# Kernel tuning notes

Measured on AMD Instinct MI355X. Metric: run time of the kernel, lower is better.

The kernel has to match this reference:

```python
import jax, jax.numpy as jnp
from jax import lax

D_MODEL = 1024
BATCH = 4
SEQ = 8192
DEPTH = 2
DEC_BATCH = 32
DEC_SEQ = 64
PAST_LEN = 2048

CHUNK = 64
PLE_DIM = 256
FFN_DIM = 2816
SB_HEADS = 8
SB_HEAD_DIM = 64
SB_WIDTH = SB_HEADS * SB_HEAD_DIM
SB_BLOCK = 128
GLA_HEADS = 4
GLA_KEY_DIM = 32
GLA_VAL_DIM = 64
GLA_KEY_WIDTH = GLA_HEADS * GLA_KEY_DIM
GLA_VAL_WIDTH = GLA_HEADS * GLA_VAL_DIM
GLA_GATE_RANK = 16
GLA_GATE_TAU = 16.0
POOL_WINDOWS = (2, 4, 8, 16)
POOL_GROUP_DIM = 64
POOL_WIDTH = len(POOL_WINDOWS) * POOL_GROUP_DIM
POOL_HIST = 15
N_BRANCH = 3
IN_SPLITS = (SB_WIDTH, SB_WIDTH, SB_WIDTH, GLA_KEY_WIDTH, GLA_KEY_WIDTH, GLA_VAL_WIDTH, GLA_GATE_RANK, GLA_VAL_WIDTH, POOL_WIDTH, N_BRANCH * D_MODEL)
IN_WIDTH = sum(IN_SPLITS)
RMS_EPS = 1e-6


def rms_norm(x, g):
    xf = x.astype(jnp.float32)
    y = xf * lax.rsqrt(jnp.mean(xf * xf, axis=-1, keepdims=True) + RMS_EPS)
    return (y * g.astype(jnp.float32)).astype(x.dtype)


def swiglu(x, w_in, w_out):
    a, b = jnp.split(x @ w_in, 2, axis=-1)
    return (jax.nn.silu(a) * b) @ w_out


def stick_breaking(q, k, v, n_past):
    B, T, H, d = q.shape
    qb = min(SB_BLOCK, T)
    nb = T // qb
    scale = SB_HEAD_DIM ** -0.5
    q_blocks = q.reshape(B, nb, qb, H, d).transpose(1, 0, 3, 2, 4)
    pos_blocks = (n_past + jnp.arange(T)).reshape(nb, qb)
    kh = k.transpose(0, 2, 1, 3)
    vh = v.transpose(0, 2, 1, 3)
    k_pos = jnp.arange(k.shape[1])

    def block(args):
        qblk, qpos = args
        z = jnp.einsum('bhqd,bhkd->bhqk', qblk, kh, preferred_element_type=jnp.float32) * scale
        mask = k_pos[None, :] < qpos[:, None]
        log_keep = jnp.where(mask, -jax.nn.softplus(z), 0.0)
        log_w = jax.nn.log_sigmoid(z) + lax.cumsum(log_keep, axis=3, reverse=True) - log_keep
        w = jnp.where(mask, jnp.exp(log_w), 0.0)
        return jnp.einsum('bhqk,bhkd->bhqd', w.astype(vh.dtype), vh)

    out = lax.map(block, (q_blocks, pos_blocks))
    return out.transpose(1, 0, 3, 2, 4).reshape(B, T, H * d)


def gla(q, k, v, log_alpha, s0):
    B, T, H, _ = q.shape
    c = min(CHUNK, T)
    n = T // c

    def chunks(a):
        return a.astype(jnp.float32).reshape(B, n, c, H, a.shape[-1]).transpose(1, 0, 3, 2, 4)

    causal = jnp.tril(jnp.ones((c, c), dtype=bool))

    def step(s, inp):
        qc, kc, vc, gc = inp
        b = jnp.cumsum(gc, axis=2)
        inter = jnp.einsum('bhtd,bhde->bhte', qc * jnp.exp(b), s)
        diff = b[:, :, :, None, :] - b[:, :, None, :, :]
        decay = jnp.exp(jnp.where(causal[:, :, None], diff, -jnp.inf))
        scores = jnp.einsum('bhtd,bhsd,bhtsd->bhts', qc, kc, decay)
        intra = jnp.einsum('bhts,bhse->bhte', scores, vc)
        b_last = b[:, :, -1:, :]
        s_new = jnp.exp(b_last[:, :, 0, :])[..., None] * s + jnp.einsum('bhsd,bhse->bhde', kc * jnp.exp(b_last - b), vc)
        return s_new, inter + intra

    s_fin, o = lax.scan(step, s0.astype(jnp.float32), (chunks(q), chunks(k), chunks(v), chunks(log_alpha)))
    return o.transpose(1, 0, 3, 2, 4).reshape(B, T, H, -1), s_fin


def pool_mixer(u, hist, n_past, pool_w, pool_scale):
    B, T, _ = u.shape
    ext = jnp.concatenate([hist.astype(jnp.float32), u.astype(jnp.float32)], axis=1)
    cs = jnp.concatenate([jnp.zeros((B, 1, POOL_WIDTH), jnp.float32), jnp.cumsum(ext, axis=1)], axis=1)
    pos = n_past + jnp.arange(T)
    uf = u.astype(jnp.float32)
    outs = []
    for gi, w in enumerate(POOL_WINDOWS):
        lo, hi = gi * POOL_GROUP_DIM, (gi + 1) * POOL_GROUP_DIM
        wsum = cs[:, POOL_HIST + 1:, lo:hi] - cs[:, POOL_HIST + 1 - w:POOL_HIST + 1 - w + T, lo:hi]
        cnt = jnp.minimum(w, pos + 1).astype(jnp.float32)[None, :, None]
        outs.append(wsum / cnt - uf[..., lo:hi])
    d = jnp.stack(outs, axis=2)
    y = jnp.einsum('btgc,gcd->btgd', d, pool_w.astype(jnp.float32)).reshape(B, T, POOL_WIDTH)
    y = y * pool_scale.astype(jnp.float32)
    return y.astype(u.dtype), ext[:, -POOL_HIST:]


def token_mixer(h, k_cache, v_cache, s0, pool_hist, w):
    B, T, _ = h.shape
    n_past = k_cache.shape[1]
    proj = h @ w['w_in']
    parts = []
    off = 0
    for size in IN_SPLITS:
        parts.append(proj[..., off:off + size])
        off += size
    q_a, k_a, v_a, q_b, k_b, v_b, r_b, o_b, u_c, gate_logits = parts

    k_a = k_a.reshape(B, T, SB_HEADS, SB_HEAD_DIM).astype(k_cache.dtype)
    v_a = v_a.reshape(B, T, SB_HEADS, SB_HEAD_DIM).astype(v_cache.dtype)
    k_all = jnp.concatenate([k_cache, k_a], axis=1)
    v_all = jnp.concatenate([v_cache, v_a], axis=1)
    y_a = stick_breaking(q_a.reshape(B, T, SB_HEADS, SB_HEAD_DIM), k_all, v_all, n_past).astype(h.dtype)

    log_alpha = jax.nn.log_sigmoid((r_b @ w['gla_w_gate'] + w['gla_b_gate']).astype(jnp.float32)) / GLA_GATE_TAU
    o, s_new = gla(q_b.reshape(B, T, GLA_HEADS, GLA_KEY_DIM) * (GLA_KEY_DIM ** -0.5),
                   k_b.reshape(B, T, GLA_HEADS, GLA_KEY_DIM),
                   v_b.reshape(B, T, GLA_HEADS, GLA_VAL_DIM),
                   log_alpha.reshape(B, T, GLA_HEADS, GLA_KEY_DIM), s0)
    o = rms_norm(o, w['gla_norm'].reshape(GLA_HEADS, GLA_VAL_DIM)).reshape(B, T, GLA_VAL_WIDTH)
    y_b = o.astype(h.dtype) * jax.nn.silu(o_b)

    y_c, pool_new = pool_mixer(u_c, pool_hist, n_past, w['pool_w'], w['pool_scale'])

    gates = jax.nn.sigmoid(gate_logits.astype(jnp.float32)).astype(h.dtype).reshape(B, T, N_BRANCH, D_MODEL)
    merged = (gates[:, :, 0] * (y_a @ w['w_branch_a'])
              + gates[:, :, 1] * (y_b @ w['w_branch_b'])
              + gates[:, :, 2] * (y_c @ w['w_branch_c']))
    return merged @ w['w_out'], k_a, v_a, s_new.astype(s0.dtype), pool_new.astype(pool_hist.dtype)


def run_trunk(x, p, k_cache, v_cache, s_gla, s_pool, weights):
    ks, vs, ss, ps = [], [], [], []
    for i in range(DEPTH):
        w = {name: arr[i] for name, arr in weights.items()}
        x = x + 0.5 * swiglu(rms_norm(x, w['ffn1_norm']), w['ffn1_w_in'], w['ffn1_w_out'])
        mix, k_new, v_new, s_new, pool_new = token_mixer(rms_norm(x, w['mix_norm']), k_cache[i], v_cache[i], s_gla[i], s_pool[i], w)
        x = x + mix
        x = x + 0.5 * swiglu(rms_norm(x, w['ffn2_norm']), w['ffn2_w_in'], w['ffn2_w_out'])
        x = x + jax.nn.sigmoid(rms_norm(x, w['ple_norm']) @ w['ple_w_gate']) * (p[i] @ w['ple_w_proj'])
        ks.append(k_new)
        vs.append(v_new)
        ss.append(s_new)
        ps.append(pool_new)
    return x, jnp.stack(ks), jnp.stack(vs), jnp.stack(ss), jnp.stack(ps)


def setup_inputs(seed: int = 0) -> dict:
    key = jax.random.key(seed)
    ks = jax.random.split(key, 32)

    def normal(k, shape, scale):
        return jax.random.normal(k, shape, jnp.float32) * scale

    return {
        'x_prompt': normal(ks[0], (BATCH, SEQ, D_MODEL), 1.0),
        'x_sample': normal(ks[1], (DEC_BATCH, DEC_SEQ, D_MODEL), 1.0),
        'cache_sb_k': normal(ks[2], (DEPTH, DEC_BATCH, PAST_LEN, SB_HEADS, SB_HEAD_DIM), 1.0),
        'cache_sb_v': normal(ks[3], (DEPTH, DEC_BATCH, PAST_LEN, SB_HEADS, SB_HEAD_DIM), 1.0),
        'state_gla': normal(ks[4], (DEPTH, DEC_BATCH, GLA_HEADS, GLA_KEY_DIM, GLA_VAL_DIM), 1.0),
        'state_pool': normal(ks[5], (DEPTH, DEC_BATCH, POOL_HIST, POOL_WIDTH), 1.0),
        'p_prompt': normal(ks[6], (DEPTH, BATCH, SEQ, PLE_DIM), 1.0),
        'p_sample': normal(ks[7], (DEPTH, DEC_BATCH, DEC_SEQ, PLE_DIM), 1.0),
        'ffn1_norm': 1.0 + normal(ks[8], (DEPTH, D_MODEL), 0.02),
        'ffn1_w_in': normal(ks[9], (DEPTH, D_MODEL, 2 * FFN_DIM), D_MODEL ** -0.5),
        'ffn1_w_out': normal(ks[10], (DEPTH, FFN_DIM, D_MODEL), FFN_DIM ** -0.5),
        'mix_norm': 1.0 + normal(ks[11], (DEPTH, D_MODEL), 0.02),
        'w_in': normal(ks[12], (DEPTH, D_MODEL, IN_WIDTH), D_MODEL ** -0.5),
        'gla_w_gate': normal(ks[13], (DEPTH, GLA_GATE_RANK, GLA_KEY_WIDTH), GLA_GATE_RANK ** -0.5),
        'gla_b_gate': normal(ks[14], (DEPTH, GLA_KEY_WIDTH), 0.01),
        'gla_norm': 1.0 + normal(ks[15], (DEPTH, GLA_VAL_WIDTH), 0.02),
        'pool_w': normal(ks[16], (DEPTH, len(POOL_WINDOWS), POOL_GROUP_DIM, POOL_GROUP_DIM), POOL_GROUP_DIM ** -0.5),
        'pool_scale': 1.0 + normal(ks[17], (DEPTH, POOL_WIDTH), 0.02),
        'w_branch_a': normal(ks[18], (DEPTH, SB_WIDTH, D_MODEL), SB_WIDTH ** -0.5),
        'w_branch_b': normal(ks[19], (DEPTH, GLA_VAL_WIDTH, D_MODEL), GLA_VAL_WIDTH ** -0.5),
        'w_branch_c': normal(ks[20], (DEPTH, POOL_WIDTH, D_MODEL), POOL_WIDTH ** -0.5),
        'w_out': normal(ks[21], (DEPTH, D_MODEL, D_MODEL), D_MODEL ** -0.5),
        'ffn2_norm': 1.0 + normal(ks[22], (DEPTH, D_MODEL), 0.02),
        'ffn2_w_in': normal(ks[23], (DEPTH, D_MODEL, 2 * FFN_DIM), D_MODEL ** -0.5),
        'ffn2_w_out': normal(ks[24], (DEPTH, FFN_DIM, D_MODEL), FFN_DIM ** -0.5),
        'ple_norm': 1.0 + normal(ks[25], (DEPTH, D_MODEL), 0.02),
        'ple_w_gate': normal(ks[26], (DEPTH, D_MODEL, D_MODEL), D_MODEL ** -0.5),
        'ple_w_proj': normal(ks[27], (DEPTH, PLE_DIM, D_MODEL), PLE_DIM ** -0.5),
        'final_norm': 1.0 + normal(ks[28], (D_MODEL,), 0.02),
    }


def reference(x_prompt, x_sample, cache_sb_k, cache_sb_v, state_gla, state_pool, p_prompt, p_sample,
              ffn1_norm, ffn1_w_in, ffn1_w_out, mix_norm, w_in, gla_w_gate, gla_b_gate, gla_norm,
              pool_w, pool_scale, w_branch_a, w_branch_b, w_branch_c, w_out,
              ffn2_norm, ffn2_w_in, ffn2_w_out, ple_norm, ple_w_gate, ple_w_proj, final_norm):
    weights = dict(ffn1_norm=ffn1_norm, ffn1_w_in=ffn1_w_in, ffn1_w_out=ffn1_w_out, mix_norm=mix_norm,
                   w_in=w_in, gla_w_gate=gla_w_gate, gla_b_gate=gla_b_gate, gla_norm=gla_norm,
                   pool_w=pool_w, pool_scale=pool_scale, w_branch_a=w_branch_a, w_branch_b=w_branch_b,
                   w_branch_c=w_branch_c, w_out=w_out, ffn2_norm=ffn2_norm, ffn2_w_in=ffn2_w_in,
                   ffn2_w_out=ffn2_w_out, ple_norm=ple_norm, ple_w_gate=ple_w_gate, ple_w_proj=ple_w_proj)
    b_prompt = x_prompt.shape[0]
    empty_kv = jnp.zeros((DEPTH, b_prompt, 0, SB_HEADS, SB_HEAD_DIM), cache_sb_k.dtype)
    zero_gla = jnp.zeros((DEPTH, b_prompt, GLA_HEADS, GLA_KEY_DIM, GLA_VAL_DIM), state_gla.dtype)
    zero_pool = jnp.zeros((DEPTH, b_prompt, POOL_HIST, POOL_WIDTH), state_pool.dtype)
    h_prompt, sb_k_prompt, sb_v_prompt, gla_state_prompt, pool_state_prompt = run_trunk(
        x_prompt, p_prompt, empty_kv, empty_kv, zero_gla, zero_pool, weights)
    h_sample, sb_k_sample, sb_v_sample, gla_state_sample, pool_state_sample = run_trunk(
# ... rest of the reference not shown
```

## Files before the change

### kernel.hip

```cpp
#include <hip/hip_runtime.h>
#include <hip/hip_cooperative_groups.h>
#include <cstdio>
#include <cstdint>
namespace cg = cooperative_groups;

#ifndef MK_SKIPMASK
#define MK_SKIPMASK 0
#endif
#ifndef MK_NOATTN
#define MK_NOATTN 0
#endif
#ifndef MK_NOGLAOUT
#define MK_NOGLAOUT 0
#endif
#ifndef MK_ONE_LAUNCH
#define MK_ONE_LAUNCH 1
#endif

#define LAS __attribute__((address_space(3)))
typedef unsigned short bf16_t;
typedef short bf16x8 __attribute__((ext_vector_type(8)));
typedef float f32x4 __attribute__((ext_vector_type(4)));
typedef unsigned u32x4 __attribute__((ext_vector_type(4)));
typedef unsigned u32x2 __attribute__((ext_vector_type(2)));
// ... 265 lines not shown
                        else { const u32x4 h4 = __builtin_bit_cast(u32x4, xv[mi][bj][0]); o0 = (f32x4){bflo(h4.x), bfhi(h4.x), bflo(h4.y), bfhi(h4.y)}; o1 = (f32x4){bflo(h4.z), bfhi(h4.z), bflo(h4.w), bfhi(h4.w)}; }
                        const f32x4 x0 = o0 + v0, x1 = o1 + v1;
                        u32x4 w; w.x = pk2(x0[0], x0[1]); w.y = pk2(x0[2], x0[3]); w.z = pk2(x1[0], x1[1]); w.w = pk2(x1[2], x1[3]);
                        *(u32x4*)(xb + off) = w;
                        float ssum = (x0[0] * x0[0] + x0[1] * x0[1]) + (x0[2] * x0[2] + x0[3] * x0[3]) + (x1[0] * x1[0] + x1[1] * x1[1]) + (x1[2] * x1[2] + x1[3] * x1[3]);
                        ssum += __shfl_xor(ssum, 16); ssum += __shfl_xor(ssum, 32);
                        if (fq == 0) ss_out[(size_t)row * 32 + u.pn * 8 + bj * 4 + wc] = ssum;
                    }
                }
                EPI_FENCE();
            }
        }
    }
};
struct EpiBranch {
    const bf16_t* proj; bf16_t* scr; bf16_t* merged; int mode;
    template <int BR>
    __device__ __forceinline__ void run(const f32x4 (&acc)[2][2][4][2], const Unit& u, int wr, int wc, int fr, int fq) const {
        const int row0 = u.pm * 256 + wr * 64 + fr, colb = u.pn * 256 + wc * 32 + 8 * fq;
#pragma unroll
        for (int ai = 0; ai < 2; ++ai) {
            if (!((u.qm >> (2 * ai)) & 3)) continue;
#pragma unroll
            for (int mp = 0; mp < 2; ++mp) {
                u32x4 gt[2][2], sv[2][2];
#pragma unroll
                for (int mi = 0; mi < 2; ++mi)
#pragma unroll
                    for (int bj = 0; bj < 2; ++bj) {
                        const int row = row0 + ai * 128 + (2 * mp + mi) * 16, col = colb + bj * 128; const size_t off = (size_t)row * D + col;
                        if (BR < 3) gt[mi][bj] = *(const u32x4*)(proj + (size_t)row * PW + C_G + BR * 1024 + col);
                        if (BR == 1 || BR == 2) sv[mi][bj] = *(const u32x4*)(scr + off);
                    }
#pragma unroll
                for (int mi = 0; mi < 2; ++mi)
#pragma unroll
                    for (int bj = 0; bj < 2; ++bj) {
                        if (!((u.qm >> (ai * 2 + bj)) & 1)) continue;
                        const int m = 2 * mp + mi, row = row0 + ai * 128 + m * 16, col = colb + bj * 128; const size_t off = (size_t)row * D + col;
                        f32x4 v0 = acc[ai][bj][m][0], v1 = acc[ai][bj][m][1];
                        if (BR < 3) { const u32x4 g4 = gt[mi][bj];
                            v0[0] *= bflo(g4.x); v0[1] *= bfhi(g4.x); v0[2] *= bflo(g4.y); v0[3] *= bfhi(g4.y);
                            v1[0] *= bflo(g4.z); v1[1] *= bfhi(g4.z); v1[2] *= bflo(g4.w); v1[3] *= bfhi(g4.w); }
                        if (BR == 1 || BR == 2) { const u32x4 p4 = sv[mi][bj]; v0[0] += bflo(p4.x); v0[1] += bfhi(p4.x); v0[2] += bflo(p4.y); v0[3] += bfhi(p4.y); v1[0] += bflo(p4.z); v1[1] += bfhi(p4.z); v1[2] += bflo(p4.w); v1[3] += bfhi(p4.w); }
                        { u32x4 w; w.x = pk2(v0[0], v0[1]); w.y = pk2(v0[2], v0[3]); w.z = pk2(v1[0], v1[1]); w.w = pk2(v1[2], v1[3]); *(u32x4*)((BR == 2 ? merged : scr) + off) = w; }
                    }
                EPI_FENCE();
            }
        }
    }
    __device__ __forceinline__ void operator()(const f32x4 (&acc)[2][2][4][2], const Unit& u, int wr, int wc, int fr, int fq, const LAS float* rt) const {
        if (mode == 1) run<3>(acc, u, wr, wc, fr, fq);
        else if (u.kind == 0) run<0>(acc, u, wr, wc, fr, fq);
        else if (u.kind == 1) run<1>(acc, u, wr, wc, fr, fq);
        else run<2>(acc, u, wr, wc, fr, fq);
    }
};

struct Args { const float* in[29]; float* out; unsigned char* ws; int ph_lo, ph_hi; };
constexpr int NPH = 26;
constexpr int LDS_BYTES = 147456;

struct Ctx {
    const float* const* in; float* out; unsigned char* ws; LAS unsigned char* lds; unsigned char* ldsg; int tid, lane, wave, G, bx;
};

enum { MAP_ID = 0, MAP_SWIGLU = 1, MAP_WIN = 2 };
__device__ __forceinline__ int map_col(int mode, int n) {
    if (mode == MAP_ID) return n;
    if (mode == MAP_SWIGLU) { const int p = n >> 8, j = n & 255; return j < 128 ? p * 128 + j : FF + p * 128 + (j - 128); }
    if (n < 2048) return n;
    if (n < 2304) return 2064 + (n - 2048);
    if (n < 2560) return 2320 + (n - 2304);
    if (n < 5632) return 2576 + (n - 2560);
    if (n < 5648) return 2048 + (n - 5632);
    return -1;
}
__device__ __forceinline__ void tconv(const Ctx& c, const float* src, int ldsrc, int K, bf16_t* dst, int lddst, int Nout, int mode, const float* g, int& toff) {
    float* tile = (float*)c.ldsg;
    const int ntn = Nout / 64, ntk = K / 256, nt = ntn * ntk;
    const int first = (c.bx + c.G - (toff % c.G)) % c.G; toff += nt;
    for (int it = first; it < nt; it += c.G) {
        const int tn = it % ntn, tk = it / ntn, n0 = tn * 64, k0 = tk * 256;
        const int nn = c.tid & 63, sc = map_col(mode, n0 + nn), kq = c.tid >> 6;
        float v[32];
#pragma unroll
        for (int i = 0; i < 32; ++i) { const int kk = kq + 8 * i; v[i] = (sc >= 0) ? src[(size_t)(k0 + kk) * ldsrc + sc] : 0.f; }
        if (g) {
#pragma unroll
            for (int i = 0; i < 32; ++i) v[i] *= g[k0 + kq + 8 * i];
        }
#pragma unroll
        for (int i = 0; i < 32; ++i) tile[(kq + 8 * i) * 65 + nn] = v[i];
        __syncthreads();
        { const int n2 = c.tid >> 3, kg = c.tid & 7;
#pragma unroll
          for (int j = 0; j < 4; ++j) { const float* s = tile + (kg * 8 + 64 * j) * 65 + n2;
              u32x4 o; o.x = pk2(s[0], s[65]); o.y = pk2(s[130], s[195]); o.z = pk2(s[260], s[325]); o.w = pk2(s[390], s[455]);
              *(u32x4*)(dst + (size_t)(n0 + n2) * lddst + k0 + kg * 8 + 64 * j) = o; } }
        __syncthreads();
    }
}
__device__ __forceinline__ float wave_sum(float v) {
#pragma unroll
    for (int o = 1; o < 64; o <<= 1) v += __shfl_xor(v, o);
    return v;
}
__device__ __forceinline__ void prologue(const Ctx& c) {
    bf16_t* W = (bf16_t*)(c.ws + WS_W);
    int toff = 0;
    for (int l = 0; l < 2; ++l) {
        bf16_t* Wl = W + (size_t)l * WL_END;
        tconv(c, c.in[9] + (size_t)l * D * 2 * FF, 2 * FF, D, Wl + WL_1IN, D, 2 * FF, MAP_SWIGLU, c.in[8] + l * D, toff);
        tconv(c, c.in[10] + (size_t)l * FF * D, D, FF, Wl + WL_1OUT, FF, D, MAP_ID, nullptr, toff);
        tconv(c, c.in[12] + (size_t)l * D * INW, INW, D, Wl + WL_IN, D, NIN, MAP_WIN, c.in[11] + l * D, toff);
        tconv(c, c.in[18] + (size_t)l * 512 * D, D, 512, Wl + WL_BR, D, D, MAP_ID, nullptr, toff);
        tconv(c, c.in[19] + (size_t)l * 256 * D, D, 256, Wl + WL_BR + 512, D, D, MAP_ID, nullptr, toff);
        tconv(c, c.in[21] + (size_t)l * D * D, D, D, Wl + WL_OUT, D, D, MAP_ID, nullptr, toff);
        tconv(c, c.in[23] + (size_t)l * D * 2 * FF, 2 * FF, D, Wl + WL_2IN, D, 2 * FF, MAP_SWIGLU, c.in[22] + l * D, toff);
        tconv(c, c.in[24] + (size_t)l * FF * D, D, FF, Wl + WL_2OUT, FF, D, MAP_ID, nullptr, toff);
        tconv(c, c.in[26] + (size_t)l * D * D, D, D, Wl + WL_PG, D, D, MAP_ID, c.in[25] + l * D, toff);
        tconv(c, c.in[27] + (size_t)l * 256 * D, D, 256, Wl + WL_PP, 256, D, MAP_ID, nullptr, toff);
        const float* pw = c.in[16] + (size_t)l * 4 * 64 * 64; const float* psc = c.in[17] + l * 256; const float* wc = c.in[20] + (size_t)l * 256 * D;
        for (int idx = c.bx * 512 + c.tid; idx < 256 * 1024; idx += c.G * 512) {
            const int n = idx & 1023, kc = idx >> 10, gq = kc >> 6, cc = kc & 63; float s = 0.f;
            for (int dd = 0; dd < 64; ++dd) s += pw[(gq * 64 + cc) * 64 + dd] * psc[gq * 64 + dd] * wc[(size_t)(gq * 64 + dd) * D + n];
            Wl[WL_BR + (size_t)n * D + 768 + kc] = (bf16_t)f2bf(s);
        }
    }
    bf16_t* xb = (bf16_t*)(c.ws + WS_XB); float* ss0 = (float*)(c.ws + WS_SS);
    for (int row = c.bx * 8 + c.wave; row < M; row += c.G * 8) {
        const float* src = row < MP ? c.in[0] + (size_t)row * D : c.in[1] + (size_t)(row - MP) * D;
        f32x4 v[4]; float s = 0.f;
#pragma unroll
        for (int j = 0; j < 4; ++j) { v[j] = *(const f32x4*)(src + c.lane * 4 + 256 * j); s += (v[j][0] * v[j][0] + v[j][1] * v[j][1]) + (v[j][2] * v[j][2] + v[j][3] * v[j][3]); }
        s = wave_sum(s);
#pragma unroll
        for (int j = 0; j < 4; ++j) { u32x2 w; w.x = pk2(v[j][0], v[j][1]); w.y = pk2(v[j][2], v[j][3]); *(u32x2*)(xb + (size_t)row * D + c.lane * 4 + 256 * j) = w; }
        if (c.lane < 32) ss0[(size_t)row * 32 + c.lane] = c.lane == 0 ? s : 0.f;
    }
    bf16_t* pb = (bf16_t*)(c.ws + WS_PB);
#pragma unroll 4
    for (size_t i4 = (size_t)c.bx * 512 + c.tid; i4 < (size_t)2 * M * 64; i4 += (size_t)c.G * 512) {
        const size_t e = i4 * 4; const int l = (int)(e / ((size_t)M * 256)); const size_t r = e - (size_t)l * M * 256; const int row = (int)(r >> 8), cc = (int)(r & 255);
        const float* src = row < MP ? c.in[6] + ((size_t)l * MP + row) * 256 + cc : c.in[7] + ((size_t)l * 2048 + (row - MP)) * 256 + cc;
        const f32x4 v = *(const f32x4*)src; u32x2 w; w.x = pk2(v[0], v[1]); w.y = pk2(v[2], v[3]); *(u32x2*)(pb + e) = w;
    }
}

__device__ __forceinline__ int next_item(const Ctx& c, int slot) {
    volatile int* sh = (volatile int*)(c.ldsg + 147392);
    __syncthreads();
    if (c.tid == 0) *sh = (int)__hip_atomic_fetch_add((unsigned*)(c.ws + WS_CTL) + 64 * (1 + slot), 1u, __ATOMIC_RELAXED, __HIP_MEMORY_SCOPE_AGENT);
    __syncthreads();
    return *sh;
}
__device__ __forceinline__ void gla_local_unit(const Ctx& c, int l, int g, int h) {
    float* L = (float*)c.ldsg; float* rs = L; float* wg = L + 1024; float* bg = L + 1536; float* la = L + 1600; float* kt = L + 3712; float* vs = L + 5824;
    const bf16_t* proj = (const bf16_t*)(c.ws + WS_BIG); const int m0 = g * 64, tid = c.tid;
    { const int e = tid * 2, row = e >> 4, cc = e & 15; const unsigned w = *(const unsigned*)(proj + (size_t)(m0 + row) * PW + C_RB + cc); rs[e] = bflo(w); rs[e + 1] = bfhi(w); }
    { const int j = tid >> 5, d = tid & 31; wg[tid] = c.in[13][(size_t)(l * 16 + j) * 128 + h * 32 + d]; }
    if (tid < 32) bg[tid] = c.in[14][l * 128 + h * 32 + tid];
    __syncthreads();
#pragma unroll
    for (int i = 0; i < 4; ++i) { const int o = tid + 512 * i, t = o >> 5, d = o & 31; float a = bg[d];
#pragma unroll
        for (int j = 0; j < 16; ++j) a += rs[t * 16 + j] * wg[j * 32 + d];
        la[t * 33 + d] = (fminf(a, 0.f) - flog(1.0f + fexp(-fabsf(a)))) * (1.0f / 16.0f); }
    __syncthreads();
    {
#pragma unroll
        for (int j = 0; j < 4; ++j) { const int d = c.wave * 4 + j; float v = la[c.lane * 33 + d];
#pragma unroll
            for (int o = 1; o < 64; o <<= 1) { const float n = __shfl_up(v, o); if (c.lane >= o) v += n; }
            la[c.lane * 33 + d] = v; }
    }
    __syncthreads();
    float* bws = (float*)(c.ws + WS_B);
#pragma unroll
    for (int i = 0; i < 4; ++i) { const int o = tid + 512 * i, t = o >> 5, d = o & 31; const float b = la[t * 33 + d];
        bws[(size_t)(m0 + t) * 128 + h * 32 + d] = b;
        kt[t * 33 + d] = bf2f(proj[(size_t)(m0 + t) * PW + C_KB + h * 32 + d]) * fexp(-b); }
    { const int t = tid >> 3, e0 = (tid & 7) * 8; const u32x4 w = *(const u32x4*)(proj + (size_t)(m0 + t) * PW + C_VB + h * 64 + e0); float* d = vs + t * 64 + e0;
      d[0] = bflo(w.x); d[1] = bfhi(w.x); d[2] = bflo(w.y); d[3] = bfhi(w.y); d[4] = bflo(w.z); d[5] = bfhi(w.z); d[6] = bflo(w.w); d[7] = bfhi(w.w); }
    __syncthreads();
    { const int d = tid >> 4, e0 = (tid & 15) * 4; f32x4 a = {0.f, 0.f, 0.f, 0.f};
      for (int t = 0; t < 64; ++t) { const float kk = kt[t * 33 + d]; const f32x4 v = *(const f32x4*)(vs + t * 64 + e0); a = a + v * kk; }
      *(f32x4*)((float*)(c.ws + WS_DS) + ((size_t)(g * 4 + h) * 32 + d) * 64 + e0) = a; }
    if (tid < 32) ((float*)(c.ws + WS_DEC))[(size_t)(g * 4 + h) * 32 + tid] = fexp(la[63 * 33 + tid]);
    __syncthreads();
}
__device__ __forceinline__ void pool_unit(const Ctx& c, int l, int g) {
    float* ext = (float*)c.ldsg;
    const bf16_t* proj = (const bf16_t*)(c.ws + WS_BIG); bf16_t* Y = (bf16_t*)(c.ws + WS_Y);
    const int m0 = g * 64, tid = c.tid; const bool samp = g >= 512; const int cidx = samp ? 0 : (g & 127);
#pragma unroll
    for (int it = 0; it < 5; ++it) { const int q = tid + 512 * it;
        if (q < 79 * 32) { const int j = q >> 5, c8 = (q & 31) * 8; float* d = ext + j * 256 + c8;
            if (j >= 15 || cidx > 0) { const u32x4 w = *(const u32x4*)(proj + (size_t)(m0 + j - 15) * PW + C_UC + c8);
                *(f32x4*)d = (f32x4){bflo(w.x), bfhi(w.x), bflo(w.y), bfhi(w.y)}; *(f32x4*)(d + 4) = (f32x4){bflo(w.z), bfhi(w.z), bflo(w.w), bfhi(w.w)}; }
            else if (samp) { const float* sp = c.in[5] + ((size_t)(l * 32 + (g - 512)) * 15 + j) * 256 + c8; *(f32x4*)d = *(const f32x4*)sp; *(f32x4*)(d + 4) = *(const f32x4*)(sp + 4); }
            else { *(f32x4*)d = (f32x4){0.f, 0.f, 0.f, 0.f}; *(f32x4*)(d + 4) = (f32x4){0.f, 0.f, 0.f, 0.f}; } } }
    __syncthreads();
    { const int cc = tid & 255, ts = tid >> 8, gi = cc >> 6, w = 2 << gi;
      for (int i = 0; i < 32; ++i) { const int t = ts * 32 + i; float s = 0.f;
          for (int j = 0; j < w; ++j) s += ext[(15 + t - j) * 256 + cc];
          const int pos = samp ? 2048 + t : cidx * 64 + t; const float cnt = (float)min(w, pos + 1);
          const float dv = s / cnt - ext[(15 + t) * 256 + cc];
          Y[(size_t)(m0 + t) * D + 768 + cc] = (bf16_t)f2bf(dv); } }
    __syncthreads();
}

__device__ __forceinline__ void scan_unit(const Ctx& c, int l, int su) {
    const float* dS = (const float*)(c.ws + WS_DS); const float* dec = (const float*)(c.ws + WS_DEC); float* St = (float*)(c.ws + WS_ST);
    int g0, n, h, idx; float S; float* outp;
    if (su < 64) { const int bh = su >> 2, b = bh >> 2; h = bh & 3; idx = (su & 3) * 512 + c.tid; g0 = b * 128; n = 128; S = 0.f; outp = c.out + O_GP + ((size_t)(l * 4 + b) * 4 + h) * 2048 + idx; }
    else { const int s2 = su - 64, sbh = s2 >> 2, sb = sbh >> 2; h = sbh & 3; idx = (s2 & 3) * 512 + c.tid; g0 = 512 + sb; n = 1; S = c.in[4][((size_t)(l * 32 + sb) * 4 + h) * 2048 + idx]; outp = c.out + O_GS + ((size_t)(l * 32 + sb) * 4 + h) * 2048 + idx; }
    const int d = idx >> 6;
#pragma unroll 8
    for (int cc = 0; cc < n; ++cc) { const size_t gh = (size_t)(g0 + cc) * 4 + h; const float dd = dS[gh * 2048 + idx], de = dec[gh * 32 + d]; St[gh * 2048 + idx] = S; S = de * (S + dd); }
    *outp = S;
}
__device__ __forceinline__ void attn_unit(const Ctx& c, int l, int au) {
    bf16_t* Ks = (bf16_t*)c.ldsg; bf16_t* Vt = (bf16_t*)(c.ldsg + 18432); int* flags = (int*)(c.ldsg + 35840);
    const bf16_t* proj = (const bf16_t*)(c.ws + WS_BIG); bf16_t* Y = (bf16_t*)(c.ws + WS_Y);
    int R0, n_past, qb, hp, sb = 0;
    if (au < 2048) { const int b = au >> 9, rem = au & 511; qb = rem >> 2; hp = rem & 3; R0 = b * 8192; n_past = 0; }
    else { const int a2 = au - 2048; sb = a2 >> 2; hp = a2 & 3; qb = 0; R0 = MP + sb * 64; n_past = 2048; }
    const int tid = c.tid, w = c.wave, lane = c.lane, fr = lane & 15, fq = lane >> 4, hsel = w >> 2, hh = 2 * hp + hsel, qsub = w & 3;
    const int qrow = R0 + qb * 64 + qsub * 16 + fr, qpos = n_past + qb * 64 + qsub * 16 + fr;
    bf16x8 qf[2];
#pragma unroll
    for (int ks = 0; ks < 2; ++ks) qf[ks] = *(const bf16x8*)(proj + (size_t)qrow * PW + C_QA + hh * 64 + 32 * ks + 8 * fq);
    f32x4 O[4];
#pragma unroll
    for (int i = 0; i < 4; ++i) O[i] = (f32x4){0.f, 0.f, 0.f, 0.f};
    float carry = 0.f; bool wdone = false;
    int kt = (n_past + qb * 64) >> 6;
    const int lh = tid >> 8, lj = (tid >> 2) & 63, d0 = (tid & 3) * 16, lhead = 2 * hp + lh;
    for (;;) {
        {
            const int kpos = kt * 64 + lj; unsigned kk[8], vv[8];
            if (kpos < n_past) {
                const size_t o = (((size_t)(l * 32 + sb) * 2048 + kpos) * 512) + lhead * 64 + d0; const float* kp = c.in[2] + o; const float* vp = c.in[3] + o;
#pragma unroll
                for (int i = 0; i < 4; ++i) { const f32x4 a = *(const f32x4*)(kp + 4 * i), b = *(const f32x4*)(vp + 4 * i); kk[2 * i] = pk2(a[0], a[1]); kk[2 * i + 1] = pk2(a[2], a[3]); vv[2 * i] = pk2(b[0], b[1]); vv[2 * i + 1] = pk2(b[2], b[3]); }
            } else {
                const bf16_t* rp = proj + (size_t)(R0 + kpos - n_past) * PW + lhead * 64 + d0;
                const u32x4 a0 = *(const u32x4*)(rp + C_KA), a1 = *(const u32x4*)(rp + C_KA + 8), b0 = *(const u32x4*)(rp + C_VA), b1 = *(const u32x4*)(rp + C_VA + 8);
                kk[0] = a0.x; kk[1] = a0.y; kk[2] = a0.z; kk[3] = a0.w; kk[4] = a1.x; kk[5] = a1.y; kk[6] = a1.z; kk[7] = a1.w;
                vv[0] = b0.x; vv[1] = b0.y; vv[2] = b0.z; vv[3] = b0.w; vv[4] = b1.x; vv[5] = b1.y; vv[6] = b1.z; vv[7] = b1.w;
            }
            bf16_t* kd = Ks + (lh * 64 + lj) * 72 + d0;
            *(u32x4*)kd = (u32x4){kk[0], kk[1], kk[2], kk[3]}; *(u32x4*)(kd + 8) = (u32x4){kk[4], kk[5], kk[6], kk[7]};
#pragma unroll
            for (int i = 0; i < 8; ++i) { Vt[(lh * 64 + d0 + 2 * i) * 68 + lj] = (bf16_t)(vv[i] & 0xffffu); Vt[(lh * 64 + d0 + 2 * i + 1) * 68 + lj] = (bf16_t)(vv[i] >> 16); }
        }
        __syncthreads();
        {
            f32x4 sa[4];
#pragma unroll
            for (int u = 0; u < 4; ++u) { sa[u] = (f32x4){0.f, 0.f, 0.f, 0.f};
#pragma unroll
                for (int ks = 0; ks < 2; ++ks) { const bf16x8 kf = *(const bf16x8*)(Ks + (hsel * 64 + 16 * u + fr) * 72 + 32 * ks + 8 * fq); sa[u] = __builtin_amdgcn_mfma_f32_16x16x32_bf16(kf, qf[ks], sa[u], 0, 0, 0); } }
            float lk[4][4], lw[4][4], ls[4], suf[4], T[4];
#pragma unroll
            for (int u = 0; u < 4; ++u) { ls[u] = 0.f;
#pragma unroll
                for (int i = 0; i < 4; ++i) { const float z = sa[u][i] * 0.125f; const int kpos = kt * 64 + 16 * u + 4 * fq + i; const bool valid = kpos < qpos;
                    const float sp = softplus(z); lk[u][i] = valid ? -sp : 0.f; lw[u][i] = valid ? (z - sp) : -1e30f; ls[u] += lk[u][i]; } }
#pragma unroll
            for (int u = 0; u < 4; ++u) { const float a = __shfl_xor(ls[u], 16), t1 = ls[u] + a, o = __shfl_xor(t1, 32); T[u] = t1 + o; suf[u] = ((fq & 1) ? 0.f : a) + ((fq & 2) ? 0.f : o); }
            float base = carry; float wv[4][4];
#pragma unroll
            for (int u = 3; u >= 0; --u) { float run = base + suf[u];
#pragma unroll
                for (int i = 3; i >= 0; --i) { wv[u][i] = fexp(lw[u][i] + run); run += lk[u][i]; }
                base += T[u]; }
            carry = base;
#pragma unroll
            for (int k2 = 0; k2 < 2; ++k2) {
                u32x4 pw; pw.x = pk2(wv[2 * k2][0], wv[2 * k2][1]); pw.y = pk2(wv[2 * k2][2], wv[2 * k2][3]); pw.z = pk2(wv[2 * k2 + 1][0], wv[2 * k2 + 1][1]); pw.w = pk2(wv[2 * k2 + 1][2], wv[2 * k2 + 1][3]);
                const bf16x8 pf = __builtin_bit_cast(bf16x8, pw);
#pragma unroll
                for (int db = 0; db < 4; ++db) { const bf16_t* vp = Vt + (hsel * 64 + 16 * db + fr) * 68 + 32 * k2 + 4 * fq; const u32x2 lo = *(const u32x2*)vp, hi = *(const u32x2*)(vp + 16);
                    const bf16x8 vf = __builtin_bit_cast(bf16x8, (u32x4){lo.x, lo.y, hi.x, hi.y}); O[db] = __builtin_amdgcn_mfma_f32_16x16x32_bf16(vf, pf, O[db], 0, 0, 0); }
            }
            wdone = __all(carry < -46.f) != 0;
        }
        --kt;
        if (lane == 0) flags[w] = wdone ? 1 : 0;
        __syncthreads();
        int alld = 1;
#pragma unroll
        for (int i = 0; i < 8; ++i) alld &= flags[i];
        if (alld || kt < 0) break;
    }
#pragma unroll
    for (int db = 0; db < 4; ++db) { u32x2 o; o.x = pk2(O[db][0], O[db][1]); o.y = pk2(O[db][2], O[db][3]); *(u32x2*)(Y + (size_t)qrow * D + hh * 64 + 16 * db + 4 * fq) = o; }
    __syncthreads();
}

__device__ __forceinline__ void gla_out_unit(const Ctx& c, int l, int g, int h) {
    float* L = (float*)c.ldsg; float* qs = L; float* ktT = L + 2112; float* vs = L + 4288; float* sc = L + 8640; float* Ss = L + 12800;
    const bf16_t* proj = (const bf16_t*)(c.ws + WS_BIG); bf16_t* Y = (bf16_t*)(c.ws + WS_Y); const float* bws = (const float*)(c.ws + WS_B);
    const int m0 = g * 64, tid = c.tid;
#pragma unroll
    for (int i = 0; i < 4; ++i) { const int o = tid + 512 * i, t = o >> 5, d = o & 31; const float b = bws[(size_t)(m0 + t) * 128 + h * 32 + d];
        const bf16_t* pr = proj + (size_t)(m0 + t) * PW + h * 32 + d;
        qs[t * 33 + d] = bf2f(pr[C_QB]) * 0.17677669529663687f * fexp(b); ktT[d * 68 + t] = bf2f(pr[C_KB]) * fexp(-b);
        Ss[o] = ((const float*)(c.ws + WS_ST))[(size_t)(g * 4 + h) * 2048 + o]; }
    { const int t = tid >> 3, e0 = (tid & 7) * 8; const u32x4 w = *(const u32x4*)(proj + (size_t)(m0 + t) * PW + C_VB + h * 64 + e0); float* d = vs + t * 68 + e0;
      d[0] = bflo(w.x); d[1] = bfhi(w.x); d[2] = bflo(w.y); d[3] = bfhi(w.y); d[4] = bflo(w.z); d[5] = bfhi(w.z); d[6] = bflo(w.w); d[7] = bfhi(w.w); }
    __syncthreads();
    const int t = tid >> 3, g8 = (tid & 7) * 8;
    { float a[8];
#pragma unroll
      for (int j = 0; j < 8; ++j) a[j] = 0.f;
      for (int d = 0; d < 32; ++d) { const float q = qs[t * 33 + d]; const f32x4 k0 = *(const f32x4*)(ktT + d * 68 + g8), k1 = *(const f32x4*)(ktT + d * 68 + g8 + 4);
#pragma unroll
          for (int j = 0; j < 4; ++j) { a[j] += q * k0[j]; a[4 + j] += q * k1[j]; } }
#pragma unroll
      for (int j = 0; j < 8; ++j) sc[t * 65 + g8 + j] = (g8 + j <= t) ? a[j] : 0.f; }
    __syncthreads();
    { float o[8];
#pragma unroll
      for (int j = 0; j < 8; ++j) o[j] = 0.f;
      for (int s = 0; s <= t; ++s) { const float p = sc[t * 65 + s]; const f32x4 v0 = *(const f32x4*)(vs + s * 68 + g8), v1 = *(const f32x4*)(vs + s * 68 + g8 + 4);
#pragma unroll
          for (int j = 0; j < 4; ++j) { o[j] += p * v0[j]; o[4 + j] += p * v1[j]; } }
      for (int d = 0; d < 32; ++d) { const float q = qs[t * 33 + d]; const f32x4 s0 = *(const f32x4*)(Ss + d * 64 + g8), s1 = *(const f32x4*)(Ss + d * 64 + g8 + 4);
#pragma unroll
          for (int j = 0; j < 4; ++j) { o[j] += q * s0[j]; o[4 + j] += q * s1[j]; } }
      float q2 = 0.f;
#pragma unroll
      for (int j = 0; j < 8; ++j) q2 += o[j] * o[j];
      q2 += __shfl_xor(q2, 1); q2 += __shfl_xor(q2, 2); q2 += __shfl_xor(q2, 4);
      const float r = __builtin_amdgcn_rsqf(q2 * (1.0f / 64.0f) + EPS);
      const u32x4 ow = *(const u32x4*)(proj + (size_t)(m0 + t) * PW + C_OB + h * 64 + g8);
      float ob[8] = {bflo(ow.x), bfhi(ow.x), bflo(ow.y), bfhi(ow.y), bflo(ow.z), bfhi(ow.z), bflo(ow.w), bfhi(ow.w)};
      const float* gn = c.in[15] + l * 256 + h * 64 + g8; float y[8];
#pragma unroll
      for (int j = 0; j < 8; ++j) y[j] = o[j] * r * gn[j] * (ob[j] * sigm(ob[j]));
      u32x4 w; w.x = pk2(y[0], y[1]); w.y = pk2(y[2], y[3]); w.z = pk2(y[4], y[5]); w.w = pk2(y[6], y[7]);
      *(u32x4*)(Y + (size_t)(m0 + t) * D + 512 + h * 64 + g8) = w; }
    __syncthreads();
}

__device__ __forceinline__ void grid_bar(unsigned* ctl, unsigned r) {
    asm volatile("s_waitcnt vmcnt(0)" ::: "memory");
    __syncthreads();
    if (threadIdx.x == 0) {
        const unsigned g = blockIdx.x & 7u, G = gridDim.x, nloc = (G - g + 7u) >> 3, ngrp = G < 8u ? G : 8u;
        unsigned* cnt = ctl + 64 * (16 + g); unsigned* gen = ctl + 64 * (24 + g); unsigned* top = ctl + 64 * 32;
        __builtin_amdgcn_fence(__ATOMIC_RELEASE, "agent");
        asm volatile("s_waitcnt vmcnt(0)" ::: "memory");
        const unsigned old = __hip_atomic_fetch_add(cnt, 1u, __ATOMIC_RELAXED, __HIP_MEMORY_SCOPE_AGENT);
        if (old + 1u == r * nloc) {
            __hip_atomic_fetch_add(top, 1u, __ATOMIC_RELAXED, __HIP_MEMORY_SCOPE_AGENT);
            while (__hip_atomic_load(top, __ATOMIC_RELAXED, __HIP_MEMORY_SCOPE_AGENT) < r * ngrp) __builtin_amdgcn_s_sleep(1);
            __hip_atomic_store(gen, r, __ATOMIC_RELAXED, __HIP_MEMORY_SCOPE_AGENT);
        } else {
            while (__hip_atomic_load(gen, __ATOMIC_RELAXED, __HIP_MEMORY_SCOPE_AGENT) < r) __builtin_amdgcn_s_sleep(1);
        }
        __builtin_amdgcn_fence(__ATOMIC_ACQUIRE, "agent");
        asm volatile("s_waitcnt vmcnt(0)" ::: "memory");
    }
    __syncthreads();
}

__global__ void __launch_bounds__(512, 2) fwd_mega(Args args) {
    extern __shared__ __attribute__((aligned(16))) unsigned char lds[];
    cg::grid_group grid = cg::this_grid();
    Ctx c; c.in = args.in; c.out = args.out; c.ws = args.ws; c.lds = (LAS unsigned char*)lds; c.ldsg = lds;
    c.tid = threadIdx.x; c.lane = c.tid & 63; c.wave = __builtin_amdgcn_readfirstlane(c.tid >> 6); c.G = gridDim.x; c.bx = blockIdx.x;
    for (int ph = args.ph_lo; ph < args.ph_hi; ++ph) {
        { int t_ = threadIdx.x; asm volatile("" : "+v"(t_)); c.tid = t_; c.lane = t_ & 63; c.wave = __builtin_amdgcn_readfirstlane(t_ >> 6); }
        unsigned char* ws = args.ws; float* outp = args.out; asm volatile("" : "+s"(ws), "+s"(outp)); c.ws = ws; c.out = outp;
        bf16_t* xb = (bf16_t*)(ws + WS_XB); bf16_t* big = (bf16_t*)(ws + WS_BIG); bf16_t* Yb = (bf16_t*)(ws + WS_Y); bf16_t* mg = (bf16_t*)(ws + WS_MG);
        float* scr = (float*)(ws + WS_SCR); float* ss0 = (float*)(ws + WS_SS); float* ss1 = ss0 + (size_t)M * 32; float* xw = outp + O_Y;
        if (ph == 0) prologue(c);
        else if (ph == 25) {
            const float* gf = args.in[28];
            for (int row = c.bx * 8 + c.wave; row < M; row += c.G * 8) { const float rs = rstd_of(ss0, row);
#pragma unroll
                for (int j = 0; j < 4; ++j) { const u32x2 h2 = *(const u32x2*)(mg + (size_t)row * D + c.lane * 4 + 256 * j); const f32x4 v = {bflo(h2.x), bfhi(h2.x), bflo(h2.y), bfhi(h2.y)}, gg = *(const f32x4*)(gf + c.lane * 4 + 256 * j);
                    *(f32x4*)(xw + (size_t)row * D + c.lane * 4 + 256 * j) = v * rs * gg; } }
        } else {
            const int l = (ph - 1) / 12, k = (ph - 1) % 12;
            if ((MK_SKIPMASK >> k) & 1) continue;
            const bf16_t* Wl = (const bf16_t*)(ws + WS_W) + (size_t)l * WL_END;
            if (k == 0 || k == 8) {
                pg8::Gemm g{(k == 0 && l > 0) ? mg : xb, Wl + (k == 0 ? WL_1IN : WL_2IN), D, D}; pg8::Sched S;     S.init(M, 2 * FF, c.G, c.bx, 16);
                EpiSwiglu E{big}; pg8::gemm_phase(c.lds, c.tid, g, S, E, ss0);
            } else if (k == 1 || k == 9 || k == 7 || k == 11) {
                pg8::Gemm g; pg8::Sched S; EpiRes E{xb, xb, nullptr, (const bf16_t*)scr, 1.f, 0, nullptr, nullptr}; const float* ssin = nullptr;
                if (k == 1 || k == 9) { g = pg8::Gemm{big, Wl + (k == 1 ? WL_1OUT : WL_2OUT), FF, FF}; S.init(M, D, c.G, c.bx, 44); S.quart = 1; E.alpha = 0.5f; E.ss_out = ss1; if (k == 1) { if (l == 0) { E.xin0 = args.in[0]; E.xin1 = args.in[1]; } else E.xsrc = mg; } }
                else if (k == 7) { g = pg8::Gemm{mg, Wl + WL_OUT, D, D}; S.init(M, D, c.G, c.bx, 16); S.quart = 1; E.ss_out = ss0; }
                else { g = pg8::Gemm{xb, Wl + WL_PG, D, D}; S.init(M, D, c.G, c.bx, 16); S.quart = 1; E.ss_out = ss0; ssin = ss1; E.mode = 1; E.xb = mg; }
                pg8::gemm_phase(c.lds, c.tid, g, S, E, ssin);
            } else if (k == 2) {
                pg8::Gemm g{xb, Wl + WL_IN, D, D}; pg8::Sched S; S.init(M, NIN, c.G, c.bx, 16); S.quart = 1;
                EpiWin E{big, outp, l}; pg8::gemm_phase(c.lds, c.tid, g, S, E, ss1);
            } else if (k == 3) {
                for (int it = next_item(c, l * 3 + 0); it < 2176 + NCH; it = next_item(c, l * 3 + 0)) { if (it < NCH) pool_unit(c, l, it); else gla_local_unit(c, l, (it - NCH) >> 2, (it - NCH) & 3); }
            } else if (k == 4) {
                for (int it = next_item(c, l * 3 + 1); it < 576 + 2176; it = next_item(c, l * 3 + 1)) { if (it < 576) scan_unit(c, l, it); else attn_unit(c, l, it - 576); }
            } else if (k == 5) {
                for (int it = next_item(c, l * 3 + 2); it < 2176; it = next_item(c, l * 3 + 2)) gla_out_unit(c, l, it >> 2, it & 3);
            } else {
                pg8::Gemm g; pg8::Sched S; EpiBranch E{big, (bf16_t*)scr, mg, 0};
                if (k == 6) { g = pg8::Gemm{Yb, Wl + WL_BR, D, D}; S.init(M, D, c.G, c.bx, 8); S.nsub = 3; S.quart = 1; }
                else { g = pg8::Gemm{(const bf16_t*)(ws + WS_PB) + (size_t)l * M * 256, Wl + WL_PP, 256, 256}; S.init(M, D, c.G, c.bx, 4); S.quart = 1; E.mode = 1; }
                pg8::gemm_phase(c.lds, c.tid, g, S, E, nullptr);
            }
        }
        if (ph + 1 < args.ph_hi) { if (args.ph_hi > 4096) grid.sync(); grid_bar((unsigned*)(args.ws + WS_CTL), (unsigned)(ph - args.ph_lo + 1)); }
    }
}

extern "C" void kernel_launch(void* const* d_in, const int* in_sizes, int n_in, void* d_out, int out_size, void* d_ws, size_t ws_size, hipStream_t stream) {
    static int grid = 0;
    if (grid == 0) {
        if (n_in != 29 || ws_size < WS_NEED) { fprintf(stderr, "kernel_launch: unexpected n_in %d / ws %zu\n", n_in, ws_size); grid = -1; return; }
        int dev = 0, cus = 0, per_cu = 0;
        (void)hipGetDevice(&dev); (void)hipDeviceGetAttribute(&cus, hipDeviceAttributeMultiprocessorCount, dev);
        (void)hipFuncSetAttribute((const void*)fwd_mega, hipFuncAttributeMaxDynamicSharedMemorySize, LDS_BYTES);
        (void)hipOccupancyMaxActiveBlocksPerMultiprocessor(&per_cu, (const void*)fwd_mega, 512, LDS_BYTES);
        (void)hipGetLastError();
        if (per_cu < 1) per_cu = 1;
        grid = cus;
    }
    if (grid < 0) return;
    (void)hipMemsetAsync((char*)d_ws + WS_CTL, 0, 16384, stream);
    Args a{};
    for (int i = 0; i < 29; ++i) a.in[i] = (const float*)d_in[i];
    a.out = (float*)d_out; a.ws = (unsigned char*)d_ws;
#if MK_ONE_LAUNCH
    a.ph_lo = 0; a.ph_hi = NPH;
    void* kargs[] = {&a};
    hipError_t e = hipLaunchCooperativeKernel((const void*)fwd_mega, dim3(grid), dim3(512), kargs, LDS_BYTES, stream);
    if (e != hipSuccess) fprintf(stderr, "cooperative launch failed: %s (grid %d)\n", hipGetErrorString(e), grid);
#else
    for (int ph = 0; ph < NPH; ++ph) { a.ph_lo = ph; a.ph_hi = ph + 1; hipLaunchKernelGGL(fwd_mega, dim3(grid), dim3(512), LDS_BYTES, stream, a); }
#endif
}
```

Baseline: 5.255 ms.

## Compute GLA chunk output with bf16 MFMA instead of scalar fp32 loops

Rewrites the gated linear attention per-chunk output unit so that the intra-chunk q·k scores, the score·V product and the q·state contribution all run as 16x16x32 bf16 MFMA instructions. The inputs are staged in LDS as bf16, with V and the state transposed to suit MFMA operands. The RMS normalisation is reduced across waves through a small LDS buffer. This removes the scalar fp32 FMA loops and the triangular per-thread loop, at the cost of bf16 rounding of the scores, the gated q/k and the recurrent state.

```diff
diff --git a/kernel.hip b/kernel.hip
--- a/kernel.hip
+++ b/kernel.hip
@@ -591,48 +591,71 @@
 }
 
 __device__ __forceinline__ void gla_out_unit(const Ctx& c, int l, int g, int h) {
-    float* L = (float*)c.ldsg; float* qs = L; float* ktT = L + 2112; float* vs = L + 4288; float* sc = L + 8640; float* Ss = L + 12800;
+    bf16_t* Qs = (bf16_t*)c.ldsg; bf16_t* Ks = Qs + 2560; bf16_t* Vt = Ks + 2560; bf16_t* ST = Vt + 4608; float* red = (float*)(ST + 2560);
     const bf16_t* proj = (const bf16_t*)(c.ws + WS_BIG); bf16_t* Y = (bf16_t*)(c.ws + WS_Y); const float* bws = (const float*)(c.ws + WS_B);
-    const int m0 = g * 64, tid = c.tid;
-#pragma unroll
-    for (int i = 0; i < 4; ++i) { const int o = tid + 512 * i, t = o >> 5, d = o & 31; const float b = bws[(size_t)(m0 + t) * 128 + h * 32 + d];
-        const bf16_t* pr = proj + (size_t)(m0 + t) * PW + h * 32 + d;
-        qs[t * 33 + d] = bf2f(pr[C_QB]) * 0.17677669529663687f * fexp(b); ktT[d * 68 + t] = bf2f(pr[C_KB]) * fexp(-b);
-        Ss[o] = ((const float*)(c.ws + WS_ST))[(size_t)(g * 4 + h) * 2048 + o]; }
-    { const int t = tid >> 3, e0 = (tid & 7) * 8; const u32x4 w = *(const u32x4*)(proj + (size_t)(m0 + t) * PW + C_VB + h * 64 + e0); float* d = vs + t * 68 + e0;
-      d[0] = bflo(w.x); d[1] = bfhi(w.x); d[2] = bflo(w.y); d[3] = bfhi(w.y); d[4] = bflo(w.z); d[5] = bfhi(w.z); d[6] = bflo(w.w); d[7] = bfhi(w.w); }
-    __syncthreads();
-    const int t = tid >> 3, g8 = (tid & 7) * 8;
-    { float a[8];
-#pragma unroll
-      for (int j = 0; j < 8; ++j) a[j] = 0.f;
-      for (int d = 0; d < 32; ++d) { const float q = qs[t * 33 + d]; const f32x4 k0 = *(const f32x4*)(ktT + d * 68 + g8), k1 = *(const f32x4*)(ktT + d * 68 + g8 + 4);
-#pragma unroll
-          for (int j = 0; j < 4; ++j) { a[j] += q * k0[j]; a[4 + j] += q * k1[j]; } }
-#pragma unroll
-      for (int j = 0; j < 8; ++j) sc[t * 65 + g8 + j] = (g8 + j <= t) ? a[j] : 0.f; }
-    __syncthreads();
-    { float o[8];
-#pragma unroll
-      for (int j = 0; j < 8; ++j) o[j] = 0.f;
-      for (int s = 0; s <= t; ++s) { const float p = sc[t * 65 + s]; const f32x4 v0 = *(const f32x4*)(vs + s * 68 + g8), v1 = *(const f32x4*)(vs + s * 68 + g8 + 4);
-#pragma unroll
-          for (int j = 0; j < 4; ++j) { o[j] += p * v0[j]; o[4 + j] += p * v1[j]; } }
-      for (int d = 0; d < 32; ++d) { const float q = qs[t * 33 + d]; const f32x4 s0 = *(const f32x4*)(Ss + d * 64 + g8), s1 = *(const f32x4*)(Ss + d * 64 + g8 + 4);
-#pragma unroll
-          for (int j = 0; j < 4; ++j) { o[j] += q * s0[j]; o[4 + j] += q * s1[j]; } }
-      float q2 = 0.f;
-#pragma unroll
-      for (int j = 0; j < 8; ++j) q2 += o[j] * o[j];
-      q2 += __shfl_xor(q2, 1); q2 += __shfl_xor(q2, 2); q2 += __shfl_xor(q2, 4);
-      const float r = __builtin_amdgcn_rsqf(q2 * (1.0f / 64.0f) + EPS);
-      const u32x4 ow = *(const u32x4*)(proj + (size_t)(m0 + t) * PW + C_OB + h * 64 + g8);
-      float ob[8] = {bflo(ow.x), bfhi(ow.x), bflo(ow.y), bfhi(ow.y), bflo(ow.z), bfhi(ow.z), bflo(ow.w), bfhi(ow.w)};
-      const float* gn = c.in[15] + l * 256 + h * 64 + g8; float y[8];
-#pragma unroll
-      for (int j = 0; j < 8; ++j) y[j] = o[j] * r * gn[j] * (ob[j] * sigm(ob[j]));
-      u32x4 w; w.x = pk2(y[0], y[1]); w.y = pk2(y[2], y[3]); w.z = pk2(y[4], y[5]); w.w = pk2(y[6], y[7]);
-      *(u32x4*)(Y + (size_t)(m0 + t) * D + 512 + h * 64 + g8) = w; }
+    const int m0 = g * 64, tid = c.tid, w = c.wave, lane = c.lane, fr = lane & 15, fq = lane >> 4;
+    {
+        const int t = tid >> 3, d0 = (tid & 7) * 4, e0 = (tid & 7) * 8;
+        const f32x4 b4 = *(const f32x4*)(bws + (size_t)(m0 + t) * 128 + h * 32 + d0);
+        const u32x2 q2 = *(const u32x2*)(proj + (size_t)(m0 + t) * PW + C_QB + h * 32 + d0), k2 = *(const u32x2*)(proj + (size_t)(m0 + t) * PW + C_KB + h * 32 + d0);
+        const u32x4 v4 = *(const u32x4*)(proj + (size_t)(m0 + t) * PW + C_VB + h * 64 + e0);
+        const int sd = tid >> 4, se0 = (tid & 15) * 4;
+        const f32x4 s4 = *(const f32x4*)((const float*)(c.ws + WS_ST) + (size_t)(g * 4 + h) * 2048 + sd * 64 + se0);
+        const float qv[4] = {bflo(q2.x), bfhi(q2.x), bflo(q2.y), bfhi(q2.y)}, kv[4] = {bflo(k2.x), bfhi(k2.x), bflo(k2.y), bfhi(k2.y)};
+        float qo[4], ko[4];
+#pragma unroll
+        for (int i = 0; i < 4; ++i) { qo[i] = qv[i] * 0.17677669529663687f * fexp(b4[i]); ko[i] = kv[i] * fexp(-b4[i]); }
+        *(u32x2*)(Qs + t * 40 + d0) = (u32x2){pk2(qo[0], qo[1]), pk2(qo[2], qo[3])};
+        *(u32x2*)(Ks + t * 40 + d0) = (u32x2){pk2(ko[0], ko[1]), pk2(ko[2], ko[3])};
+        const unsigned vw[4] = {v4.x, v4.y, v4.z, v4.w};
+#pragma unroll
+        for (int i = 0; i < 4; ++i) { Vt[(e0 + 2 * i) * 72 + t] = (bf16_t)(vw[i] & 0xffffu); Vt[(e0 + 2 * i + 1) * 72 + t] = (bf16_t)(vw[i] >> 16); }
+#pragma unroll
+        for (int i = 0; i < 4; ++i) ST[(se0 + i) * 40 + sd] = (bf16_t)f2bf(s4[i]);
+    }
+    __syncthreads();
+    const int tb = w & 3, ebase = (w >> 2) * 2, tl = 16 * tb + fr;
+    const bf16x8 qf = *(const bf16x8*)(Qs + tl * 40 + 8 * fq);
+    f32x4 sa[4];
+#pragma unroll
+    for (int u = 0; u < 4; ++u) { sa[u] = (f32x4){0.f, 0.f, 0.f, 0.f};
+        if (u <= tb) { const bf16x8 kf = *(const bf16x8*)(Ks + (16 * u + fr) * 40 + 8 * fq); sa[u] = __builtin_amdgcn_mfma_f32_16x16x32_bf16(kf, qf, sa[u], 0, 0, 0);
+            if (u == tb) {
+#pragma unroll
+                for (int i = 0; i < 4; ++i) sa[u][i] = (4 * fq + i <= fr) ? sa[u][i] : 0.f; } } }
+    f32x4 O[2];
+#pragma unroll
+    for (int eb = 0; eb < 2; ++eb) {
+        const int erow = 16 * (ebase + eb) + fr;
+        const bf16x8 stf = *(const bf16x8*)(ST + erow * 40 + 8 * fq);
+        O[eb] = __builtin_amdgcn_mfma_f32_16x16x32_bf16(stf, qf, (f32x4){0.f, 0.f, 0.f, 0.f}, 0, 0, 0);
+#pragma unroll
+        for (int k2 = 0; k2 < 2; ++k2) {
+            if (2 * k2 <= tb) {
+                u32x4 pw; pw.x = pk2(sa[2 * k2][0], sa[2 * k2][1]); pw.y = pk2(sa[2 * k2][2], sa[2 * k2][3]); pw.z = pk2(sa[2 * k2 + 1][0], sa[2 * k2 + 1][1]); pw.w = pk2(sa[2 * k2 + 1][2], sa[2 * k2 + 1][3]);
+                const bf16_t* vp = Vt + erow * 72 + 32 * k2 + 4 * fq; const u32x2 lo = *(const u32x2*)vp, hi = *(const u32x2*)(vp + 16);
+                O[eb] = __builtin_amdgcn_mfma_f32_16x16x32_bf16(__builtin_bit_cast(bf16x8, (u32x4){lo.x, lo.y, hi.x, hi.y}), __builtin_bit_cast(bf16x8, pw), O[eb], 0, 0, 0);
+            }
+        }
+    }
+    float q2s = 0.f;
+#pragma unroll
+    for (int eb = 0; eb < 2; ++eb)
+#pragma unroll
+        for (int i = 0; i < 4; ++i) q2s += O[eb][i] * O[eb][i];
+    q2s += __shfl_xor(q2s, 16); q2s += __shfl_xor(q2s, 32);
+    if (fq == 0) red[w * 16 + fr] = q2s;
+    __syncthreads();
+    const float r = __builtin_amdgcn_rsqf((red[w * 16 + fr] + red[(w ^ 4) * 16 + fr]) * (1.0f / 64.0f) + EPS);
+#pragma unroll
+    for (int eb = 0; eb < 2; ++eb) {
+        const int ecol = h * 64 + 16 * (ebase + eb) + 4 * fq;
+        const u32x2 ow = *(const u32x2*)(proj + (size_t)(m0 + tl) * PW + C_OB + ecol); const f32x4 gn = *(const f32x4*)(c.in[15] + l * 256 + ecol);
+        const float ob[4] = {bflo(ow.x), bfhi(ow.x), bflo(ow.y), bfhi(ow.y)}; float y[4];
+#pragma unroll
+        for (int i = 0; i < 4; ++i) y[i] = O[eb][i] * r * gn[i] * (ob[i] * sigm(ob[i]));
+        *(u32x2*)(Y + (size_t)(m0 + tl) * D + 512 + ecol) = (u32x2){pk2(y[0], y[1]), pk2(y[2], y[3])};
+    }
     __syncthreads();
 }
 
```

New measurement: 5.032 ms. -4.2%, faster.
